# Performance work log

Hardware: AMD Instinct MI355X
Metric: run time of the kernel (lower is better)

## Reference

```python
import jax, jax.numpy as jnp
from jax import lax

D_MODEL = 1024
BATCH = 8
SEQ = 2048
DEPTH = 2
DEC_BATCH = 128
DEC_SEQ = 8
PAST_LEN = 2048

N_MIXERS = 2
N_A = (DEPTH + 1) // 2
N_B = DEPTH // 2
RW_HEAD = 64
RW_HEADS = D_MODEL // RW_HEAD
RW_DECAY_LORA = 64
RW_AAA_LORA = 64
RW_GATE_LORA = 160
RW_GN_EPS = 64e-5
ATT_GROUPS = ((128, 1), (512, 4), (2048, 16))
N_GROUPS = 3
ATT_HEADS = 8
ATT_HEAD_DIM = 64
ATT_WIDTH = ATT_HEADS * ATT_HEAD_DIM
ATT_SCALE = ATT_HEAD_DIM ** -0.5
ROT_DIM = ATT_HEAD_DIM // 4
ROPE_THETA = 500000.0
D_FF = 2816
CONV_W = 3
NORM_EPS = 1e-6
F32 = jnp.float32


def rmsnorm(x, g):
    xf = x.astype(F32)
    y = xf * lax.rsqrt(jnp.mean(xf * xf, axis=-1, keepdims=True) + NORM_EPS)
    return (y * g.astype(F32)).astype(x.dtype)


def rope(x, pos):
    half = ROT_DIM // 2
    inv = jnp.power(ROPE_THETA, -jnp.arange(half, dtype=F32) / half)
    ang = pos.astype(F32)[:, None] * inv[None, :]
    cos = jnp.cos(ang)[None, :, None, :]
    sin = jnp.sin(ang)[None, :, None, :]
    xf = x.astype(F32)
    x1, x2 = xf[..., :half], xf[..., half:ROT_DIM]
    out = jnp.concatenate([x1 * cos - x2 * sin, x2 * cos + x1 * sin, xf[..., ROT_DIM:]], axis=-1)
    return out.astype(x.dtype)


def rwkv7_mix(xn, shift_prev, s0, p):
    (mu, wr, wk, wv, wo, w0, w1, w2, a0, a1, a2, g1, g2, k_k, k_a, r_k, lnx_g, lnx_b) = p
    b, t, d = xn.shape
    h, n = RW_HEADS, RW_HEAD
    prev = jnp.concatenate([shift_prev[:, None, :].astype(xn.dtype), xn[:, :-1]], axis=1)
    xx = prev - xn
    xr, xw, xk, xv, xa, xg = [xn + xx * mu[i] for i in range(6)]
    r = xr @ wr
    k = xk @ wk
    v = xv @ wv
    w = -jax.nn.softplus(-(w0 + jnp.tanh(xw @ w1) @ w2)) - 0.5
    a = jax.nn.sigmoid(a0 + (xa @ a1) @ a2)
    g = jax.nn.sigmoid(xg @ g1) @ g2
    heads = lambda z: z.reshape(b, t, h, n).astype(F32)
    kk = heads(k * k_k)
    kk = kk / jnp.maximum(jnp.linalg.norm(kk, axis=-1, keepdims=True), 1e-12)
    k = k * (1 + (a - 1) * k_a)
    r_h, k_h, v_h, a_h = heads(r), heads(k), heads(v), heads(a)
    decay = jnp.exp(-jnp.exp(heads(w)))

    def step(S, inp):
        r_t, d_t, k_t, v_t, kk_t, a_t = inp
        sk = jnp.einsum('bhvk,bhk->bhv', S, kk_t)
        S = (S * d_t[:, :, None, :] - sk[..., None] * (kk_t * a_t)[:, :, None, :]
             + v_t[..., None] * k_t[:, :, None, :])
        return S, jnp.einsum('bhvk,bhk->bhv', S, r_t)

    tm = lambda z: jnp.swapaxes(z, 0, 1)
    s_fin, ys = lax.scan(step, s0.astype(F32),
                         (tm(r_h), tm(decay), tm(k_h), tm(v_h), tm(kk), tm(a_h)))
    y = tm(ys)
    mean = jnp.mean(y, axis=-1, keepdims=True)
    var = jnp.mean(jnp.square(y - mean), axis=-1, keepdims=True)
    y = ((y - mean) * lax.rsqrt(var + RW_GN_EPS)).reshape(b, t, d) * lnx_g + lnx_b
    bonus = jnp.sum(r_h * k_h * r_k, axis=-1, keepdims=True) * v_h
    y = (y + bonus.reshape(b, t, d)).astype(xn.dtype)
    out = (y * g) @ wo
    return out, xn[:, -1], s_fin.astype(s0.dtype)


def dilated_group_prompt(q, k, v, window, dil):
    b, s, h, e = q.shape
    blk = window // dil
    n_sub = s // dil
    nb = -(-n_sub // blk)
    lp = nb * blk

    def sub(z):
        z = z.reshape(b, n_sub, dil, h, e).transpose(0, 2, 1, 3, 4)
        return jnp.pad(z, ((0, 0), (0, 0), (0, lp - n_sub), (0, 0), (0, 0)))

    def band(z):
        z = jnp.pad(sub(z), ((0, 0), (0, 0), (blk, 0), (0, 0), (0, 0))).reshape(b, dil, nb + 1, blk, h, e)
        return jnp.concatenate([z[:, :, :-1], z[:, :, 1:]], axis=3)

    qb = sub(q).reshape(b, dil, nb, blk, h, e)
    kb, vb = band(k), band(v)
    sc = jnp.einsum('bdnqhe,bdnkhe->bdnqhk', qb, kb, preferred_element_type=F32) * ATT_SCALE
    qi = jnp.arange(blk)[:, None]
    kj = jnp.arange(2 * blk)[None, :]
    dist = qi + blk - kj
    kidx = jnp.arange(nb)[:, None, None] * blk + kj[None] - blk
    valid = (dist >= 0)[None] & (dist <= blk)[None] & (kidx >= 0)
    sc = jnp.where(valid[None, None, :, :, None, :], sc, -jnp.inf)
    lse = jax.nn.logsumexp(sc, axis=-1)
    pr = jnp.exp(sc - lse[..., None])
    o = jnp.einsum('bdnqhk,bdnkhe->bdnqhe', pr, vb.astype(F32))
    o = o.reshape(b, dil, lp, h, e)[:, :, :n_sub].transpose(0, 2, 1, 3, 4).reshape(b, s, h, e)
    lse = lse.reshape(b, dil, lp, h)[:, :, :n_sub].transpose(0, 2, 1, 3).reshape(b, s, h)
    return o, lse


def dilated_group_sample(q, k_all, v_all, window, dil, offset):
    t = q.shape[1]
    nk = window // dil + 1
    idx = offset + jnp.arange(t)[:, None] - dil * jnp.arange(nk)[None, :]
    valid = idx >= 0
    idx = jnp.maximum(idx, 0)
    kg = jnp.take(k_all, idx, axis=1)
    vg = jnp.take(v_all, idx, axis=1)
    sc = jnp.einsum('bthe,btjhe->bthj', q, kg, preferred_element_type=F32) * ATT_SCALE
    sc = jnp.where(valid[None, :, None, :], sc, -jnp.inf)
    lse = jax.nn.logsumexp(sc, axis=-1)
    pr = jnp.exp(sc - lse[..., None])
    o = jnp.einsum('bthj,btjhe->bthe', pr, vg.astype(F32))
    return o, lse


def dilated_attention(xn, pos, bufs, wqkv, wo):
    b, t, _ = xn.shape
    qkv = (xn @ wqkv).reshape(b, t, 3, N_GROUPS, ATT_HEADS, ATT_HEAD_DIM)
    outs, lses, new = [], [], []
    for gi in range(N_GROUPS):
        window, dil = ATT_GROUPS[gi]
        q = rope(qkv[:, :, 0, gi], pos)
        k = rope(qkv[:, :, 1, gi], pos)
        v = qkv[:, :, 2, gi]
        if bufs is None:
            o, lse = dilated_group_prompt(q, k, v, window, dil)
            keep = min(window, t)
            new.append(jnp.stack([k[:, t - keep:], v[:, t - keep:]], axis=2))
        else:
            buf = bufs[gi].astype(k.dtype)
            k_all = jnp.concatenate([buf[:, :, 0], k], axis=1)
            v_all = jnp.concatenate([buf[:, :, 1], v], axis=1)
            o, lse = dilated_group_sample(q, k_all, v_all, window, dil, buf.shape[1])
            new.append(jnp.stack([k, v], axis=2))
        outs.append(o)
        lses.append(lse)
    wts = jax.nn.softmax(jnp.stack(lses), axis=0)
    o = jnp.sum(wts[..., None] * jnp.stack(outs), axis=0)
    y = o.reshape(b, t, ATT_WIDTH).astype(xn.dtype) @ wo
    return y, new


def conv_ffn(xn, prev, wup, cw, cb, wdown):
    t = xn.shape[1]
    hid = xn @ wup
    hp = jnp.concatenate([prev.astype(hid.dtype), hid], axis=1)
    c = cb
    for j in range(CONV_W):
        c = c + hp[:, j:j + t] * cw[j]
    gate, val = jnp.split(c, 2, axis=-1)
    out = (jax.nn.gelu(gate, approximate=True) * val) @ wdown
    return out, hp[:, t:]


def run_trunk(x, pos, shift0, wkv0, kv_bufs, conv0, norm_g, rw, at_wqkv, at_wo, ff):
    new_shift, new_wkv, new_conv = [], [], []
    new_kv = [[], [], []]
    ia = 0
    ib = 0
    for layer in range(DEPTH):
        g = norm_g[layer]
        hn = rmsnorm(x, g[0])
        if layer % N_MIXERS == 0:
            mo, sh, st = rwkv7_mix(hn, shift0[ia], wkv0[ia], [p[ia] for p in rw])
            new_shift.append(sh)
            new_wkv.append(st)
            ia += 1
        else:
            bufs = None if kv_bufs is None else [buf[ib] for buf in kv_bufs]
            mo, kvs = dilated_attention(hn, pos, bufs, at_wqkv[ib], at_wo[ib])
            for gi in range(N_GROUPS):
                new_kv[gi].append(kvs[gi])
            ib += 1
        x = x + rmsnorm(mo, g[1])
        hn = rmsnorm(x, g[2])
        fo, cs = conv_ffn(hn, conv0[layer], ff[0][layer], ff[1][layer], ff[2][layer], ff[3][layer])
        new_conv.append(cs)
        x = x + rmsnorm(fo, g[3])
    kv_out = [jnp.stack(kv) for kv in new_kv]
    return x, jnp.stack(new_shift), jnp.stack(new_wkv), kv_out, jnp.stack(new_conv)


def setup_inputs(seed: int = 0) -> dict:
    key = jax.random.key(seed)
    ks = iter(jax.random.split(key, 64))
    nrm = lambda shape, scale=1.0: jax.random.normal(next(ks), shape, F32) * scale
    D = D_MODEL
    H, N = RW_HEADS, RW_HEAD
    F2 = 2 * D_FF
    wl = [min(w, PAST_LEN) for (w, _) in ATT_GROUPS]
    kvshape = lambda L: (N_B, DEC_BATCH, L, 2, ATT_HEADS, ATT_HEAD_DIM)
    return {
        'x_prompt': nrm((BATCH, SEQ, D)),
        'x_sample': nrm((DEC_BATCH, DEC_SEQ, D)),
        'state_shift': nrm((N_A, DEC_BATCH, D)),
        'state_wkv': nrm((N_A, DEC_BATCH, H, N, N), 0.3),
        'cache_kv_w128': nrm(kvshape(wl[0])),
        'cache_kv_w512': nrm(kvshape(wl[1])),
        'cache_kv_w2048': nrm(kvshape(wl[2])),
        'state_conv': nrm((DEPTH, DEC_BATCH, CONV_W - 1, F2)),
        'norm_g': 1.0 + nrm((DEPTH, 4, D), 0.05),
        'rw_mu': jax.random.uniform(next(ks), (N_A, 6, D), F32),
        'rw_wr': nrm((N_A, D, D), D ** -0.5),
        'rw_wk': nrm((N_A, D, D), D ** -0.5),
        'rw_wv': nrm((N_A, D, D), D ** -0.5),
        'rw_wo': nrm((N_A, D, D), D ** -0.5),
        'rw_w0': nrm((N_A, D), 0.5),
        'rw_w1': nrm((N_A, D, RW_DECAY_LORA), D ** -0.5),
        'rw_w2': nrm((N_A, RW_DECAY_LORA, D), 0.3 * RW_DECAY_LORA ** -0.5),
        'rw_a0': nrm((N_A, D), 0.5),
        'rw_a1': nrm((N_A, D, RW_AAA_LORA), D ** -0.5),
        'rw_a2': nrm((N_A, RW_AAA_LORA, D), 0.3 * RW_AAA_LORA ** -0.5),
        'rw_g1': nrm((N_A, D, RW_GATE_LORA), D ** -0.5),
        'rw_g2': nrm((N_A, RW_GATE_LORA, D), RW_GATE_LORA ** -0.5),
        'rw_kk': 0.85 + nrm((N_A, D), 0.05),
        'rw_ka': 1.0 + nrm((N_A, D), 0.05),
        'rw_rk': nrm((N_A, H, N), 0.1),
        'rw_lnx_g': 1.0 + nrm((N_A, D), 0.05),
        'rw_lnx_b': nrm((N_A, D), 0.02),
        'at_wqkv': nrm((N_B, D, 3 * N_GROUPS * ATT_WIDTH), D ** -0.5),
        'at_wo': nrm((N_B, ATT_WIDTH, D), ATT_WIDTH ** -0.5),
        'ff_wup': nrm((DEPTH, D, F2), D ** -0.5),
        'ff_conv_w': nrm((DEPTH, CONV_W, F2), CONV_W ** -0.5),
        'ff_conv_b': nrm((DEPTH, F2), 0.02),
        'ff_wdown': nrm((DEPTH, D_FF, D), D_FF ** -0.5),
    }


def reference(x_prompt, x_sample, state_shift, state_wkv, cache_kv_w128, cache_kv_w512,
              cache_kv_w2048, state_conv, norm_g, rw_mu, rw_wr, rw_wk, rw_wv, rw_wo,
              rw_w0, rw_w1, rw_w2, rw_a0, rw_a1, rw_a2, rw_g1, rw_g2, rw_kk, rw_ka, rw_rk,
              rw_lnx_g, rw_lnx_b, at_wqkv, at_wo, ff_wup, ff_conv_w, ff_conv_b, ff_wdown):
    rw = (rw_mu, rw_wr, rw_wk, rw_wv, rw_wo, rw_w0, rw_w1, rw_w2, rw_a0, rw_a1, rw_a2,
          rw_g1, rw_g2, rw_kk, rw_ka, rw_rk, rw_lnx_g, rw_lnx_b)
    ff = (ff_wup, ff_conv_w, ff_conv_b, ff_wdown)
    dt = x_prompt.dtype
    bp, tp = x_prompt.shape[0], x_prompt.shape[1]
    ts = x_sample.shape[1]
    pos_p = jnp.arange(tp, dtype=jnp.int32)
    y_prompt, p_shift, p_wkv, p_kv, p_conv = run_trunk(
        x_prompt, pos_p,
        jnp.zeros((N_A, bp, D_MODEL), dt),
        jnp.zeros((N_A, bp, RW_HEADS, RW_HEAD, RW_HEAD), dt),
        None,
# ... rest of the reference not shown
```

## Files before the change

### kernel.hip

```cpp
#include <hip/hip_runtime.h>
#include <cstdio>
#include <cstdint>
namespace pg8 {
#define PG8_LAS __attribute__((address_space(3)))
typedef unsigned short bf16_t;
typedef short bf16x8 __attribute__((ext_vector_type(8)));
typedef float f32x4 __attribute__((ext_vector_type(4)));
typedef float f32x2 __attribute__((ext_vector_type(2)));
typedef unsigned u32x4 __attribute__((ext_vector_type(4)));
typedef unsigned u32x2 __attribute__((ext_vector_type(2)));
constexpr int BM = 256, BK = 64, HALF = 128, HTB = HALF * BK * 2  , STAGE_BYTES = 8 * HTB, NXCD = 8, WGM = 8;

__host__ __device__ __forceinline__ int lds_byte(int r, int c) { const int st = (r >> 4) * 2 + (c >> 5), rr = r & 15, cc = c & 31, ob = rr * 64 + cc * 2; return st * 1024 + (ob ^ (((ob >> 9) & 1) << 5)); }
__host__ __device__ __forceinline__ void stage_rc(int b, int& R, int& C) { const int st = b / 1024, sb = b % 1024, swz = sb ^ (((sb >> 9) & 1) << 5); R = (st >> 1) * 16 + swz / 64; C = (st & 1) * 32 + (swz % 64) / 2; }
__host__ __device__ __forceinline__ int perm32(int rho) { const int n = rho >> 4, i = rho & 15; return 8 * (i >> 2) + 4 * n + (i & 3); }

struct Unit { int pm, pn; };
struct Gemm { const bf16_t* A; const bf16_t* Bt; int M, N, K; size_t a_sel_bytes; };

struct StaticOrder {
    int nM, nN, nwg, G, c;
    __host__ __device__ __forceinline__ void init(int M, int N, int G_, int c_) { nM = M / BM; nN = N / BM; nwg = nM * nN; G = G_; c = c_; }
    __host__ __device__ __forceinline__ bool next(int i, Unit& u) const {
        const long L = (long)i * G + c; if (L >= nwg) return false;
        int wgid = (int)L; { const int q = nwg / NXCD, r = nwg % NXCD, xcd = wgid % NXCD, off = wgid / NXCD; wgid = (xcd < r ? xcd * (q + 1) : r * (q + 1) + (xcd - r) * q) + off; }
        const int nig = WGM * nN, gid = wgid / nig, fm = gid * WGM, gsz = (nM - fm) < WGM ? (nM - fm) : WGM;
        u.pm = fm + ((wgid % nig) % gsz); u.pn = (wgid % nig) / gsz; return true;
    }
    __device__ __forceinline__ void a_ready(const Unit&) const {}
    __device__ __forceinline__ void done(const Unit&) const {}
};

__device__ __forceinline__ unsigned cvt_pk_bf16(float lo, float hi) { unsigned r; asm volatile("v_cvt_pk_bf16_f32 %0, %1, %2" : "=v"(r) : "v"(lo), "v"(hi)); return r; }
__device__ __forceinline__ float fast_tanh(float x) { return 1.0f - 2.0f / (1.0f + __expf(2.0f * x)); }
__device__ __forceinline__ float fast_sigmoid(float x) { return 1.0f / (1.0f + __expf(-x)); }

struct EpiF32 {
    static constexpr bool PERM = false, AFTER_DRAIN = false;
    static __device__ __forceinline__ int asel(int) { return 0; }
    float* C; int ldc;
    __device__ __forceinline__ void operator()(const f32x4 (&acc)[2][2][4][2], const Unit& u, int wr, int wc, int fr, int fq) const {
        const int row0 = u.pm * BM + wr * 64 + fr, col0 = u.pn * BM + wc * 32 + 4 * fq;
#pragma unroll
        for (int ai = 0; ai < 2; ++ai)
#pragma unroll
            for (int m = 0; m < 4; ++m) { float* rowp = C + (size_t)(row0 + ai * HALF + m * 16) * ldc + col0;
#pragma unroll
                for (int bj = 0; bj < 2; ++bj)
#pragma unroll
                    for (int n = 0; n < 2; ++n) *(f32x4*)(rowp + bj * HALF + n * 16) = acc[ai][bj][m][n]; }
    }
};
struct EpiBf16 {
    static constexpr bool PERM = true, AFTER_DRAIN = false;
    static __device__ __forceinline__ int asel(int) { return 0; }
    bf16_t* O; int ldc;
    __device__ __forceinline__ void operator()(const f32x4 (&acc)[2][2][4][2], const Unit& u, int wr, int wc, int fr, int fq) const {
        const int row0 = u.pm * BM + wr * 64 + fr, col0 = u.pn * BM + wc * 32 + 8 * fq;
#pragma unroll
        for (int ai = 0; ai < 2; ++ai)
#pragma unroll
            for (int m = 0; m < 4; ++m) { bf16_t* rowp = O + (size_t)(row0 + ai * HALF + m * 16) * ldc + col0;
#pragma unroll
                for (int bj = 0; bj < 2; ++bj) { const f32x4 v0 = acc[ai][bj][m][0], v1 = acc[ai][bj][m][1];
                    u32x4 w; w.x = cvt_pk_bf16(v0[0], v0[1]); w.y = cvt_pk_bf16(v0[2], v0[3]); w.z = cvt_pk_bf16(v1[0], v1[1]); w.w = cvt_pk_bf16(v1[2], v1[3]);
                    *(u32x4*)(rowp + bj * HALF) = w; } }
    }
};
constexpr size_t RKV_STRIDE = (size_t)17408 * 1024;
// ... 140 lines not shown
                                     : "=&v"(r1[0]), "=&v"(r1[1]), "=&v"(r1[2]), "=&v"(r1[3]), "=&v"(r2[0]), "=&v"(r2[1]), "=&v"(r2[2]), "=&v"(r2[3]) : "v"(a[0]), "v"(a[1]), "v"(a[2]), "v"(a[3]));
                        if (m == 0) { h1 = fr >= 1 ? r1 : e1; h2 = fr >= 2 ? r2 : (fr == 0 ? e2 : e1); }
                        else { h1 = fr >= 1 ? r1 : p1; h2 = fr >= 2 ? r2 : p2; }
                        p1 = r1; p2 = r2;
                        acc[ai][s][m][n] = bb + w0 * h2 + w1 * h1 + w2 * a;
                        __builtin_amdgcn_sched_barrier(0);
                    }
                }
                asm volatile("" ::: "memory"); __builtin_amdgcn_sched_barrier(0);
            }
#pragma unroll
        for (int ai = 0; ai < 2; ++ai)
#pragma unroll
            for (int m = 0; m < 4; ++m) { const int row = row0 + ai * HALF + m * 16; u32x4 o;
                { const f32x4 g = acc[ai][0][m][0], v = acc[ai][1][m][0]; o.x = cvt_pk_bf16(gelu_tanh_f(g[0]) * v[0], gelu_tanh_f(g[1]) * v[1]); o.y = cvt_pk_bf16(gelu_tanh_f(g[2]) * v[2], gelu_tanh_f(g[3]) * v[3]); }
                { const f32x4 g = acc[ai][0][m][1], v = acc[ai][1][m][1]; o.z = cvt_pk_bf16(gelu_tanh_f(g[0]) * v[0], gelu_tanh_f(g[1]) * v[1]); o.w = cvt_pk_bf16(gelu_tanh_f(g[2]) * v[2], gelu_tanh_f(g[3]) * v[3]); }
                *(u32x4*)(ACT + (size_t)row * FFc + cg) = o; }
    }
};
template <class Epi, class Sched, bool ALIGN_EPI = false, bool SP2 = false>
__device__ __forceinline__ void gemm_phase(PG8_LAS unsigned char* lds, const Gemm g, const Sched& S, const Epi& E) {
    const int tid = threadIdx.x, wid = __builtin_amdgcn_readfirstlane(tid >> 6), lane = tid & 63, wr = wid >> 2, wc = wid & 3, fr = lane & 15, fq = lane >> 4;
    int K = g.K; asm volatile("" : "+s"(K));
    const int nt = K / BK;
    unsigned voffA[2], voffB[2];
#pragma unroll
    for (int i = 0; i < 2; ++i) { int R, C; stage_rc(tid * 16 + i * 8192, R, C); const int Rb = Epi::PERM ? ((R & ~31) + perm32(R & 31)) : R;
        voffA[i] = (unsigned)(R * K + C) * 2u; voffB[i] = (unsigned)(Rb * K + C) * 2u; }
    const size_t kstep = (size_t)(BK * 2);
    const size_t hstep = (size_t)HALF * K * 2;
    const size_t tstep = 2 * hstep;
    const unsigned ldsw = (unsigned)wid * 1024u;
    const int aoff = lds_byte(wr * 64 + fr, fq * 8), boff = lds_byte(wc * 32 + fr, fq * 8);
#define PG8_SA(b, h) (((b) * 2 + (h)) * HTB)
#define PG8_SB(b, h) ((4 + (b) * 2 + (h)) * HTB)
#define PG8_STAGE(bufoff, gbase, voff) do { _Pragma("unroll") for (int _i = 0; _i < 2; ++_i) \
        __builtin_amdgcn_global_load_lds((const unsigned*)((const char*)(gbase) + (voff)[_i]), (PG8_LAS unsigned*)(lds + (bufoff) + ldsw + _i * 8192), 16, 0, 0); } while (0)
#define PG8_LDA(dst, b, h) do { _Pragma("unroll") for (int m = 0; m < 4; ++m) _Pragma("unroll") for (int k = 0; k < 2; ++k) dst[m][k] = *(const PG8_LAS bf16x8*)(lds + PG8_SA(b, h) + aoff + m * 2048 + k * 1024); } while (0)
#define PG8_LDB(dst, b, h) do { _Pragma("unroll") for (int n = 0; n < 2; ++n) _Pragma("unroll") for (int k = 0; k < 2; ++k) dst[n][k] = *(const PG8_LAS bf16x8*)(lds + PG8_SB(b, h) + boff + n * 2048 + k * 1024); } while (0)
#define PG8_MMA(ai, bj, At, Bt) do { __builtin_amdgcn_s_setprio(1); _Pragma("unroll") for (int m = 0; m < 4; ++m) _Pragma("unroll") for (int n = 0; n < 2; ++n) _Pragma("unroll") for (int k = 0; k < 2; ++k) \
        acc[ai][bj][m][n] = __builtin_amdgcn_mfma_f32_16x16x32_bf16(Bt[n][k], At[m][k], acc[ai][bj][m][n], 0, 0, 0); __builtin_amdgcn_s_setprio(0); } while (0)
#define PG8_WAIT_V(n) asm volatile("s_waitcnt vmcnt(" #n ")" ::: "memory")
#define PG8_WAIT_L(n) asm volatile("s_waitcnt lgkmcnt(" #n ")" ::: "memory")
#define PG8_BAR __builtin_amdgcn_s_barrier()
#define PG8_SCHED __builtin_amdgcn_sched_barrier(0)
    Unit cur, nxt; int ui = 0;
    if (!S.next(0, cur)) return;
    f32x4 acc[2][2][4][2];
#pragma unroll
    for (int a = 0; a < 2; ++a)
#pragma unroll
        for (int b = 0; b < 2; ++b)
#pragma unroll
            for (int m = 0; m < 4; ++m)
#pragma unroll
                for (int n = 0; n < 2; ++n) acc[a][b][m][n] = (f32x4){0.f, 0.f, 0.f, 0.f};
    bf16x8 At[4][2], B0[2][2], B1[2][2];
    const char* cA = (const char*)g.A + (size_t)Epi::asel(cur.pn) * g.a_sel_bytes + (size_t)cur.pm * tstep; const char* cB = (const char*)g.Bt + (size_t)cur.pn * tstep;
    S.a_ready(cur);
    if constexpr (SP2) {
        PG8_STAGE(PG8_SB(0, 0), cB, voffB); PG8_STAGE(PG8_SB(0, 1), cB + hstep, voffB); PG8_STAGE(PG8_SA(0, 0), cA, voffA); PG8_STAGE(PG8_SA(0, 1), cA + hstep, voffA);
        if (wr == 1) PG8_BAR;
        PG8_WAIT_V(2); PG8_BAR;
        PG8_STAGE(PG8_SB(1, 0), cB + kstep, voffB); PG8_STAGE(PG8_SA(1, 0), cA + kstep, voffA); PG8_STAGE(PG8_SB(1, 1), cB + hstep + kstep, voffB);
        PG8_WAIT_V(6); PG8_BAR;
    } else {
        PG8_STAGE(PG8_SB(0, 0), cB, voffB); PG8_STAGE(PG8_SA(0, 0), cA, voffA); PG8_STAGE(PG8_SB(0, 1), cB + hstep, voffB); PG8_STAGE(PG8_SA(0, 1), cA + hstep, voffA);
        if (wr == 1) PG8_BAR;
        PG8_WAIT_V(4); PG8_BAR;
        PG8_STAGE(PG8_SB(1, 0), cB + kstep, voffB); PG8_STAGE(PG8_SA(1, 0), cA + kstep, voffA); PG8_STAGE(PG8_SB(1, 1), cB + hstep + kstep, voffB);
        PG8_WAIT_V(6); PG8_BAR;
    }
    for (;;) {
        const bool has_next = S.next(ui + 1, nxt);
        const char* nA = has_next ? (const char*)g.A + (size_t)Epi::asel(nxt.pn) * g.a_sel_bytes + (size_t)nxt.pm * tstep : cA; const char* nB = has_next ? (const char*)g.Bt + (size_t)nxt.pn * tstep : cB;
        for (int t = 0; t < nt; t += 2) {
            const bool last = (t == nt - 2);
            const char* a1 = cA + (size_t)(t + 1) * kstep;
            const char* a2 = last ? nA : cA + (size_t)(t + 2) * kstep; const char* b2 = last ? nB : cB + (size_t)(t + 2) * kstep;
            const char* a3 = a2 + kstep; const char* b3 = b2 + kstep;
            if (last && has_next) S.a_ready(nxt);
            if constexpr (SP2) {
            PG8_LDB(B0, 0, 0); PG8_LDB(B1, 0, 1); PG8_SCHED; PG8_LDA(At, 0, 0); PG8_STAGE(PG8_SA(1, 1), a1 + hstep, voffA);
            PG8_WAIT_V(8); PG8_WAIT_L(0); PG8_BAR; PG8_MMA(0, 0, At, B0); PG8_MMA(0, 1, At, B1); PG8_BAR; PG8_SCHED;
            PG8_LDA(At, 0, 1); PG8_STAGE(PG8_SB(0, 0), b2, voffB); PG8_STAGE(PG8_SB(0, 1), b2 + hstep, voffB); PG8_STAGE(PG8_SA(0, 0), a2, voffA);
            PG8_WAIT_V(8); PG8_WAIT_L(0); PG8_BAR; PG8_MMA(1, 0, At, B0); PG8_MMA(1, 1, At, B1); PG8_BAR; PG8_SCHED;
            PG8_LDB(B0, 1, 0); PG8_LDB(B1, 1, 1); PG8_SCHED; PG8_LDA(At, 1, 0); PG8_STAGE(PG8_SA(0, 1), a2 + hstep, voffA);
            PG8_WAIT_V(8); PG8_WAIT_L(0); PG8_BAR; PG8_MMA(0, 0, At, B0); PG8_MMA(0, 1, At, B1); PG8_BAR; PG8_SCHED;
            PG8_LDA(At, 1, 1); PG8_STAGE(PG8_SB(1, 0), b3, voffB); PG8_STAGE(PG8_SB(1, 1), b3 + hstep, voffB); PG8_STAGE(PG8_SA(1, 0), a3, voffA);
            PG8_WAIT_V(8); PG8_WAIT_L(0); PG8_BAR; PG8_MMA(1, 0, At, B0); PG8_MMA(1, 1, At, B1); PG8_BAR; PG8_SCHED;
            } else {
            PG8_LDB(B0, 0, 0); PG8_SCHED; PG8_LDA(At, 0, 0); PG8_STAGE(PG8_SA(1, 1), a1 + hstep, voffA);
            PG8_WAIT_L(8); PG8_BAR; PG8_WAIT_L(0); PG8_MMA(0, 0, At, B0); PG8_BAR; PG8_SCHED;
            PG8_LDB(B1, 0, 1); PG8_STAGE(PG8_SB(0, 0), b2, voffB);
            PG8_BAR; PG8_WAIT_L(0); PG8_MMA(0, 1, At, B1); PG8_BAR;
            PG8_LDA(At, 0, 1); PG8_STAGE(PG8_SA(0, 0), a2, voffA);
            PG8_BAR; PG8_WAIT_L(0); PG8_MMA(1, 0, At, B0); PG8_BAR; PG8_SCHED;
            PG8_STAGE(PG8_SB(0, 1), b2 + hstep, voffB);
// ... 41 lines not shown
using pg8::fast_tanh; using pg8::fast_sigmoid;

constexpr int D = 1024, PB = 8, PT = 2048, SBN = 128, STN = 8;
constexpr int MP = PB * PT, MS = SBN * STN, M = MP + MS;
constexpr int RH = 16, FF = 2816, F2 = 5632, AH = 8, AW = 512, NQKV = 4608;
constexpr float NORM_EPS = 1e-6f, GN_EPS = 64e-5f;
constexpr size_t O_YP = 0, O_YS = O_YP + (size_t)MP * D, O_PSHIFT = O_YS + (size_t)MS * D, O_PWKV = O_PSHIFT + (size_t)PB * D,
    O_PKV128 = O_PWKV + (size_t)PB * RH * 64 * 64, O_PKV512 = O_PKV128 + (size_t)PB * 128 * 1024, O_PKV2048 = O_PKV512 + (size_t)PB * 512 * 1024,
    O_PCONV = O_PKV2048 + (size_t)PB * 2048 * 1024, O_SSHIFT = O_PCONV + (size_t)2 * PB * 2 * F2, O_SWKV = O_SSHIFT + (size_t)SBN * D,
    O_SKV128 = O_SWKV + (size_t)SBN * RH * 64 * 64, O_SKV512 = O_SKV128 + (size_t)SBN * 8 * 1024, O_SKV2048 = O_SKV512 + (size_t)SBN * 8 * 1024,
    O_SCONV = O_SKV2048 + (size_t)SBN * 8 * 1024, O_END = O_SCONV + (size_t)2 * SBN * 2 * F2;
static_assert(O_END == 55107584, "output size");
constexpr size_t MiB = 1u << 20;
constexpr size_t WS_CTL = 0, CTL_ZERO_BYTES = 1 * MiB;
constexpr size_t WS_ROPE = 1 * MiB;
constexpr size_t WS_W1CAT = 2 * MiB, WS_WL2 = 10 * MiB, WS_WORW = 13 * MiB, WS_WUP0 = 15 * MiB, WS_WDN0 = 26 * MiB, WS_WQKV = 32 * MiB, WS_WOAT = 41 * MiB, WS_WUP1 = 42 * MiB, WS_WDN1 = 53 * MiB;
constexpr size_t RB16 = (size_t)M * D * 2, RF32 = (size_t)M * D * 4;
constexpr size_t WS_XM = 64 * MiB;
constexpr size_t WS_R = WS_XM + 6 * RB16, WS_K = WS_R + RF32, WS_V = WS_K + RF32, WS_DC = WS_V + RF32, WS_AA = WS_DC + RF32, WS_GG = WS_AA + RF32;
constexpr size_t WS_L2A = WS_GG + RF32;
constexpr size_t WS_Y = WS_L2A + 13 * MiB, WS_BONUS = WS_Y + RF32, WS_YG = WS_BONUS + 2 * MiB, WS_MO = WS_YG + RB16;
constexpr size_t WS_X1 = WS_MO + RF32, WS_X2 = WS_X1 + RF32, WS_X3 = WS_X2 + RF32, WS_XN = WS_X3 + RF32;
constexpr size_t WS_HID = WS_XN + RB16;
constexpr size_t WS_ACT = WS_HID + (size_t)M * F2 * 2;
constexpr size_t WS_QKV = WS_ACT + (size_t)M * FF * 2;
constexpr size_t WS_OG = WS_QKV + (size_t)M * NQKV * 2;
constexpr size_t WS_LSE = WS_OG + (size_t)3 * M * AW * 2;
constexpr size_t WS_OM = WS_LSE + 2 * MiB;
constexpr size_t WS_END = WS_OM + (size_t)M * AW * 2 + MiB;
static_assert(WS_W1CAT + (size_t)3840 * 1024 * 2 <= WS_WL2 && WS_WL2 + (size_t)3072 * 384 * 2 <= WS_WORW && WS_WUP0 + (size_t)F2 * D * 2 <= WS_WDN0 && WS_WDN0 + (size_t)D * FF * 2 <= WS_WQKV &&
              WS_WQKV + (size_t)NQKV * D * 2 <= WS_WOAT && WS_WUP1 + (size_t)F2 * D * 2 <= WS_WDN1 && WS_WDN1 + (size_t)D * FF * 2 <= WS_XM && (size_t)M * 384 * 2 <= 13 * MiB && (size_t)3 * M * 8 * 4 <= 2 * MiB, "ws map");
constexpr int CW_TMO = 0, CW_BAR = 4096;

constexpr int NWAVES = 8;
constexpr int RING_OFF = 0, RING_BYTES = 131072;
constexpr int LDSCTL_OFF = RING_BYTES, MISC_OFF = LDSCTL_OFF + 320;
constexpr int EX_OFF = MISC_OFF + 128;
constexpr int LDS_BYTES = 147456;

#define GAS __attribute__((address_space(1)))
#define LAS __attribute__((address_space(3)))
typedef unsigned short bf16;
typedef unsigned v4u __attribute__((ext_vector_type(4)));
typedef unsigned v2u __attribute__((ext_vector_type(2)));
typedef float f32x4 __attribute__((ext_vector_type(4)));
typedef float f32x2 __attribute__((ext_vector_type(2)));
// ... 237 lines not shown
        cur = nxt;
    }
#ifdef SCAN_DUP_STEPS
    ((float*)(ws + WS_ACT))[(size_t)C.bid * 512 + C.tid] = dacc + D01.x + D01.y + D23.x + D23.y;
#endif
#undef SC_FETCH
#undef SC_STAGE
#undef SC_STEP
}
__device__ __forceinline__ void scan_post_phase(const Ctx& C, const In& in, unsigned char* ws) {
    const float* Yb = (const float*)(ws + WS_Y); const float* Vb = (const float*)(ws + WS_V); const float* Gb = (const float*)(ws + WS_GG); const float* Bon = (const float*)(ws + WS_BONUS);
    bf16* YG = (bf16*)(ws + WS_YG); const float* lg = in.p[25]; const float* lb = in.p[26];
    for (int m = C.gw; m < M; m += C.NGW) {
#pragma unroll
        for (int j = 0; j < 4; ++j) { const int col = 4 * C.lane + 256 * j, head = 4 * j + (C.lane >> 4); const size_t o = (size_t)m * D + col;
            const f32x4 y = *(const GAS f32x4*)(Yb + o); const float mean = row16_sum((y.x + y.y) + (y.z + y.w)) * (1.f / 64.f);
            const f32x4 d = y - mean; const float var = row16_sum((d.x * d.x + d.y * d.y) + (d.z * d.z + d.w * d.w)) * (1.f / 64.f);
            const float rs = 1.0f / sqrtf(var + GN_EPS), bon = Bon[(size_t)m * 16 + head];
            const f32x4 vv = *(const GAS f32x4*)(Vb + o), gg = *(const GAS f32x4*)(Gb + o), g4 = *(const GAS f32x4*)(lg + col), b4 = *(const GAS f32x4*)(lb + col);
            const f32x4 r = (d * rs * g4 + b4 + vv * bon) * gg;
            v2u w; w.x = pk2(r.x, r.y); w.y = pk2(r.z, r.w); *(GAS v2u*)(YG + o) = w; }
    }
}
__device__ __forceinline__ void rowwise_phase(const Ctx& C, const In& in, const float* xin, const float* mo, const float* g1, float* xout, const float* g2, bf16* xn) {
    for (int m = C.gw; m < M; m += C.NGW) {
        const float* xr = xin ? xin + (size_t)m * D : (m < MP ? in.p[0] + (size_t)m * D : in.p[1] + (size_t)(m - MP) * D);
        f32x4 a[4], x[4]; float ss = 0.f;
#pragma unroll
        for (int j = 0; j < 4; ++j) { a[j] = *(const GAS f32x4*)(mo + (size_t)m * D + 4 * C.lane + 256 * j); x[j] = *(const GAS f32x4*)(xr + 4 * C.lane + 256 * j);
            ss += (a[j].x * a[j].x + a[j].y * a[j].y) + (a[j].z * a[j].z + a[j].w * a[j].w); }
        const float rs = 1.0f / sqrtf(wave_sum(ss) * (1.f / D) + NORM_EPS); float s2 = 0.f;
#pragma unroll
        for (int j = 0; j < 4; ++j) { const int col = 4 * C.lane + 256 * j; x[j] = x[j] + a[j] * rs * *(const GAS f32x4*)(g1 + col);
            *(GAS f32x4*)(xout + (size_t)m * D + col) = x[j]; s2 += (x[j].x * x[j].x + x[j].y * x[j].y) + (x[j].z * x[j].z + x[j].w * x[j].w); }
        if (xn) { const float r2 = 1.0f / sqrtf(wave_sum(s2) * (1.f / D) + NORM_EPS);
#pragma unroll
            for (int j = 0; j < 4; ++j) { const int col = 4 * C.lane + 256 * j; const f32x4 r = x[j] * r2 * *(const GAS f32x4*)(g2 + col);
                v2u w; w.x = pk2(r.x, r.y); w.y = pk2(r.z, r.w); *(GAS v2u*)(xn + (size_t)m * D + col) = w; } }
    }
}
__device__ __forceinline__ float gelu_tanh(float x) { const float u = 0.7978845608028654f * (x + 0.044715f * x * x * x); return 0.5f * x * (1.0f + fast_tanh(u)); }
__device__ __forceinline__ void unpack8(const v4u w, float* f) { f[0] = bflo(w.x); f[1] = bfhi(w.x); f[2] = bflo(w.y); f[3] = bfhi(w.y); f[4] = bflo(w.z); f[5] = bfhi(w.z); f[6] = bflo(w.w); f[7] = bfhi(w.w); }
__device__ __forceinline__ void fixup_phase(const Ctx& C, unsigned char* ws, const float* cw, const float* cb, const float* sc) {
    const float* HALO = (const float*)(ws + WS_HID); const float* RAWS = (const float*)(ws + WS_HID + 8 * MiB); bf16* ACT = (bf16*)(ws + WS_ACT);
    constexpr int NC4 = FF / 4, NPROMPT = 56 * 2 * NC4, NSAMPLE = SBN * 2 * NC4;
    for (int idx = C.bid * 512 + C.tid; idx < NPROMPT + NSAMPLE; idx += C.G * 512) {
        const float *p0[2], *p1[2], *p2[2]; int c; size_t orow;
        if (idx < NPROMPT) { const int q = idx / NC4, r = q & 1, pi = q >> 1, pm = (pi / 7) * 8 + 1 + (pi % 7); c = (idx % NC4) * 4; orow = (size_t)pm * 256 + r;
#pragma unroll
            for (int s = 0; s < 2; ++s) { const size_t co = (size_t)s * FF + c; p0[s] = HALO + ((size_t)pm * 4 + r) * F2 + co;
                p1[s] = HALO + (r == 1 ? ((size_t)pm * 4 + 0) : ((size_t)(pm - 1) * 4 + 3)) * F2 + co; p2[s] = HALO + ((size_t)(pm - 1) * 4 + (r == 0 ? 2 : 3)) * F2 + co; }
        } else { const int q = (idx - NPROMPT) / NC4, t = q & 1, b = q >> 1, rs = b * 8 + t; c = ((idx - NPROMPT) % NC4) * 4; orow = (size_t)MP + rs;
// ... 157 lines not shown
        float a[8], b[8], c[8];
        unpack8(*(const GAS v4u*)(OG + ((size_t)0 * M + m) * AW + 8 * c8), a); unpack8(*(const GAS v4u*)(OG + ((size_t)1 * M + m) * AW + 8 * c8), b); unpack8(*(const GAS v4u*)(OG + ((size_t)2 * M + m) * AW + 8 * c8), c);
        float o[8];
#pragma unroll
        for (int e = 0; e < 8; ++e) o[e] = w0 * a[e] + w1 * b[e] + w2 * c[e];
        v4u w; w.x = pk2(o[0], o[1]); w.y = pk2(o[2], o[3]); w.z = pk2(o[4], o[5]); w.w = pk2(o[6], o[7]);
        *(GAS v4u*)(OM + (size_t)m * AW + 8 * c8) = w; }
}

#ifndef MK_ONE_LAUNCH
#define MK_ONE_LAUNCH 1
#endif
#ifndef REP_MASK
#define REP_MASK 0
#endif
#ifndef ONLY
#define ONLY -1
#endif
constexpr int N_PHASES = 21;
struct Args { In in; float* out; unsigned char* ws; int ph_lo, ph_hi; };
typedef const __attribute__((address_space(4))) In* KIn;
__device__ __forceinline__ KIn launder_kernarg() { unsigned long long p = (unsigned long long)__builtin_amdgcn_kernarg_segment_ptr(); asm volatile("" : "+s"(p)); return (KIn)p; }
#define IN_LOAD() In in; { KIn kp_ = launder_kernarg(); _Pragma("unroll") for (int i_ = 0; i_ < 33; ++i_) in.p[i_] = kp_->p[i_]; }
#define GEMM_PHASE(EPI, Aoff, Boff, Nn, Kk, ASEL, ...) { pg8::Gemm g{(const bf16*)(ws + (Aoff)), (const bf16*)(ws + (Boff)), M, (Nn), (Kk), (ASEL)}; pg8::StaticOrder S; S.init(M, (Nn), C.G, C.bid); \
        pg8::EPI E{__VA_ARGS__}; pg8::gemm_phase<pg8::EPI, pg8::StaticOrder, true, true>(ring, g, S, E); }
#define DOWN_PHASE(Boff, layer) GEMM_PHASE(EpiF32, WS_ACT, Boff, D, FF, 0, (float*)(ws + WS_MO), D)
#define FIX_PHASE(layer) { IN_LOAD(); fixup_phase(C, ws, in.p[30] + (size_t)(layer) * 3 * F2, in.p[31] + (size_t)(layer) * F2, in.p[7] + (size_t)(layer) * SBN * 2 * F2); }
#define UP_PHASE(Boff, layer) { IN_LOAD(); GEMM_PHASE(EpiConv, WS_XN, Boff, F2, D, 0, (bf16*)(ws + WS_ACT), (float*)(ws + WS_HID), (float*)(ws + WS_HID + 8 * MiB), out + O_PCONV + (size_t)(layer) * PB * 2 * F2, out + O_SCONV + (size_t)(layer) * SBN * 2 * F2, \
        in.p[30] + (size_t)(layer) * 3 * F2, in.p[31] + (size_t)(layer) * F2, (LAS float*)(C.lds + EX_OFF)) }

#define PBODY_0 { IN_LOAD(); p0_prologue(C, in, ws, out); }
#define PBODY_1 GEMM_PHASE(EpiG1, WS_XM, WS_W1CAT, 3840, D, RB16, (float*)(ws + WS_R), (bf16*)(ws + WS_L2A))
#define PBODY_2 { IN_LOAD(); GEMM_PHASE(EpiL2, WS_L2A, WS_WL2, 3072, 384, 0, (float*)(ws + WS_DC), in.p[14], in.p[17]) }
#define PBODY_3 { IN_LOAD(); scan_phase(C, in, ws, out); }
#define PBODY_4 { IN_LOAD(); scan_post_phase(C, in, ws); }
#define PBODY_5 GEMM_PHASE(EpiF32, WS_YG, WS_WORW, D, D, 0, (float*)(ws + WS_MO), D)
#define PBODY_6 { IN_LOAD(); rowwise_phase(C, in, nullptr, (const float*)(ws + WS_MO), in.p[8] + 1 * D, (float*)(ws + WS_X1), in.p[8] + 2 * D, (bf16*)(ws + WS_XN)); }
#define PBODY_7 UP_PHASE(WS_WUP0, 0)
#define PBODY_8 FIX_PHASE(0)
#define PBODY_9 DOWN_PHASE(WS_WDN0, 0)
#define PBODY_10 { IN_LOAD(); rowwise_phase(C, in, (const float*)(ws + WS_X1), (const float*)(ws + WS_MO), in.p[8] + 3 * D, (float*)(ws + WS_X2), in.p[8] + 4 * D, (bf16*)(ws + WS_XN)); }
#define PBODY_11 GEMM_PHASE(EpiBf16, WS_XN, WS_WQKV, NQKV, D, 0, (bf16*)(ws + WS_QKV), NQKV)
#define PBODY_12 { IN_LOAD(); rope_phase(C, in, ws, out); }
#define PBODY_13 { attn_phase(C, launder_kernarg(), ws, out); }
#define PBODY_14 { merge_phase(C, ws); }
#define PBODY_15 GEMM_PHASE(EpiF32, WS_OM, WS_WOAT, D, AW, 0, (float*)(ws + WS_MO), D)
#define PBODY_16 { IN_LOAD(); rowwise_phase(C, in, (const float*)(ws + WS_X2), (const float*)(ws + WS_MO), in.p[8] + 5 * D, (float*)(ws + WS_X3), in.p[8] + 6 * D, (bf16*)(ws + WS_XN)); }
#define PBODY_17 UP_PHASE(WS_WUP1, 1)
#define PBODY_18 FIX_PHASE(1)
#define PBODY_19 DOWN_PHASE(WS_WDN1, 1)
#define PBODY_20 { IN_LOAD(); rowwise_phase(C, in, (const float*)(ws + WS_X3), (const float*)(ws + WS_MO), in.p[8] + 7 * D, out + O_YP, nullptr, nullptr); }

__global__ void __launch_bounds__(NWAVES * 64, 2) fwd(Args args) {
    extern __shared__ __attribute__((aligned(16))) unsigned char lds[];
    Ctx C; C.lds = (LAS unsigned char*)lds; C.tid = threadIdx.x; C.lane = C.tid & 63; C.wave = __builtin_amdgcn_readfirstlane(C.tid >> 6);
    C.G = gridDim.x; C.bid = blockIdx.x; C.gw = C.bid * NWAVES + C.wave; C.NGW = C.G * NWAVES;
    unsigned char* ws = args.ws; float* out = args.out;
    volatile LAS unsigned* MISC = (volatile LAS unsigned*)(C.lds + MISC_OFF);
    for (int u = C.tid; u < (LDS_BYTES - LDSCTL_OFF) / 4; u += NWAVES * 64) ((LAS unsigned*)(C.lds + LDSCTL_OFF))[u] = 0u;
    __syncthreads();
    XcdBarrier bar; bar.bar = (unsigned*)(ws + WS_CTL) + CW_BAR; bar.x = 0; bar.st = nullptr;
    const int lo = args.ph_lo, hi = args.ph_hi;
    if (hi - lo > 1) bar = xcd_barrier_post((unsigned*)(ws + WS_CTL) + CW_BAR, MISC + 8);
    LAS unsigned char* ring = C.lds + RING_OFF;
#define IN(k) ((ONLY < 0 || ONLY == (k)) && lo <= (k) && (k) < hi)
#define PHASE(k) if (IN(k)) PBODY_##k if (IN(k) && ((REP_MASK >> (k)) & 1)) { if (hi - lo > 1) xcd_barrier(bar); PBODY_##k } if (IN(k) && IN((k) + 1)) xcd_barrier(bar);
    PHASE(0) PHASE(1) PHASE(2) PHASE(3) PHASE(4) PHASE(5) PHASE(6) PHASE(7) PHASE(8) PHASE(9) PHASE(10) PHASE(11) PHASE(12) PHASE(13) PHASE(14) PHASE(15) PHASE(16) PHASE(17) PHASE(18) PHASE(19) PHASE(20)
#undef IN
#undef PHASE
}

extern "C" void kernel_launch(void* const* d_in, const int* in_sizes, int n_in, void* d_out, int out_size, void* d_ws, size_t ws_size, hipStream_t stream) {
    static int grid = 0;
    if (grid == 0) {
// ... 21 lines not shown
```

Measured before the change: 2.584 ms.

## Split-K the decode-row tiles of the D-output GEMMs into slab partials

For the GEMMs that produce D-wide outputs (RWKV out-proj, attention out-proj, FFN down), the 1024 decode rows beyond the prompt no longer form ordinary full-K tiles. Their 16 tiles are instead split along K into 256-wide slabs that extra work units run in parallel, each writing fp32 partials to a new workspace region. The following rowwise norm phase sums the slabs for those rows. The aim is to spread the tail tiles across more workgroups and reduce load imbalance at the end of the phase, at the cost of extra fp32 partial traffic and a reduction loop in the rowwise phase.

```diff
diff --git a/kernel.hip b/kernel.hip
--- a/kernel.hip
+++ b/kernel.hip
@@ -15,17 +15,29 @@
 __host__ __device__ __forceinline__ void stage_rc(int b, int& R, int& C) { const int st = b / 1024, sb = b % 1024, swz = sb ^ (((sb >> 9) & 1) << 5); R = (st >> 1) * 16 + swz / 64; C = (st & 1) * 32 + (swz % 64) / 2; }
 __host__ __device__ __forceinline__ int perm32(int rho) { const int n = rho >> 4, i = rho & 15; return 8 * (i >> 2) + 4 * n + (i & 3); }
 
-struct Unit { int pm, pn; };
+struct Unit { int pm, pn, kt0, nkt, slab; };
 struct Gemm { const bf16_t* A; const bf16_t* Bt; int M, N, K; size_t a_sel_bytes; };
 
 struct StaticOrder {
-    int nM, nN, nwg, G, c;
-    __host__ __device__ __forceinline__ void init(int M, int N, int G_, int c_) { nM = M / BM; nN = N / BM; nwg = nM * nN; G = G_; c = c_; }
+    int nM, nN, nwg, G, c, KT;
+    __host__ __device__ __forceinline__ void init(int M, int N, int G_, int c_, int K) { nM = M / BM; nN = N / BM; nwg = nM * nN; G = G_; c = c_; KT = K / BK; }
     __host__ __device__ __forceinline__ bool next(int i, Unit& u) const {
         const long L = (long)i * G + c; if (L >= nwg) return false;
         int wgid = (int)L; { const int q = nwg / NXCD, r = nwg % NXCD, xcd = wgid % NXCD, off = wgid / NXCD; wgid = (xcd < r ? xcd * (q + 1) : r * (q + 1) + (xcd - r) * q) + off; }
         const int nig = WGM * nN, gid = wgid / nig, fm = gid * WGM, gsz = (nM - fm) < WGM ? (nM - fm) : WGM;
-        u.pm = fm + ((wgid % nig) % gsz); u.pn = (wgid % nig) / gsz; return true;
+        u.pm = fm + ((wgid % nig) % gsz); u.pn = (wgid % nig) / gsz; u.kt0 = 0; u.nkt = KT; u.slab = -1; return true;
+    }
+    __device__ __forceinline__ void a_ready(const Unit&) const {}
+    __device__ __forceinline__ void done(const Unit&) const {}
+};
+struct SplitOrder {
+    StaticOrder P; int nsl, G, c;
+    __host__ __device__ __forceinline__ void init(int G_, int c_, int K) { P.init(64 * BM, 1024, G_, c_, K); G = G_; c = c_; nsl = K / (4 * BK); }
+    __host__ __device__ __forceinline__ bool next(int i, Unit& u) const {
+        const int nreg = c < P.nwg ? (P.nwg - c + G - 1) / G : 0;
+        if (i < nreg) return P.next(i, u);
+        const int j = (i - nreg) * G + c; if (j >= 16 * nsl) return false;
+        const int su = j / nsl, sl = j % nsl; u.pm = 64 + (su >> 2); u.pn = su & 3; u.kt0 = 4 * sl; u.nkt = 4; u.slab = sl; return true;
     }
     __device__ __forceinline__ void a_ready(const Unit&) const {}
     __device__ __forceinline__ void done(const Unit&) const {}
@@ -45,6 +57,23 @@
         for (int ai = 0; ai < 2; ++ai)
 #pragma unroll
             for (int m = 0; m < 4; ++m) { float* rowp = C + (size_t)(row0 + ai * HALF + m * 16) * ldc + col0;
+#pragma unroll
+                for (int bj = 0; bj < 2; ++bj)
+#pragma unroll
+                    for (int n = 0; n < 2; ++n) *(f32x4*)(rowp + bj * HALF + n * 16) = acc[ai][bj][m][n]; }
+    }
+};
+struct EpiF32S {
+    static constexpr bool PERM = false, AFTER_DRAIN = false;
+    static __device__ __forceinline__ int asel(int) { return 0; }
+    float* C; float* SLAB;
+    __device__ __forceinline__ void operator()(const f32x4 (&acc)[2][2][4][2], const Unit& u, int wr, int wc, int fr, int fq) const {
+        const int row0 = u.pm * BM + wr * 64 + fr, col0 = u.pn * BM + wc * 32 + 4 * fq;
+        float* base = u.slab < 0 ? C + (size_t)row0 * 1024 + col0 : SLAB + ((size_t)u.slab * 1024 + (row0 - 16384)) * 1024 + col0;
+#pragma unroll
+        for (int ai = 0; ai < 2; ++ai)
+#pragma unroll
+            for (int m = 0; m < 4; ++m) { float* rowp = base + (size_t)(ai * HALF + m * 16) * 1024;
 #pragma unroll
                 for (int bj = 0; bj < 2; ++bj)
 #pragma unroll
@@ -231,7 +260,6 @@
 __device__ __forceinline__ void gemm_phase(PG8_LAS unsigned char* lds, const Gemm g, const Sched& S, const Epi& E) {
     const int tid = threadIdx.x, wid = __builtin_amdgcn_readfirstlane(tid >> 6), lane = tid & 63, wr = wid >> 2, wc = wid & 3, fr = lane & 15, fq = lane >> 4;
     int K = g.K; asm volatile("" : "+s"(K));
-    const int nt = K / BK;
     unsigned voffA[2], voffB[2];
 #pragma unroll
     for (int i = 0; i < 2; ++i) { int R, C; stage_rc(tid * 16 + i * 8192, R, C); const int Rb = Epi::PERM ? ((R & ~31) + perm32(R & 31)) : R;
@@ -265,7 +293,7 @@
 #pragma unroll
                 for (int n = 0; n < 2; ++n) acc[a][b][m][n] = (f32x4){0.f, 0.f, 0.f, 0.f};
     bf16x8 At[4][2], B0[2][2], B1[2][2];
-    const char* cA = (const char*)g.A + (size_t)Epi::asel(cur.pn) * g.a_sel_bytes + (size_t)cur.pm * tstep; const char* cB = (const char*)g.Bt + (size_t)cur.pn * tstep;
+    const char* cA = (const char*)g.A + (size_t)Epi::asel(cur.pn) * g.a_sel_bytes + (size_t)cur.pm * tstep + (size_t)cur.kt0 * kstep; const char* cB = (const char*)g.Bt + (size_t)cur.pn * tstep + (size_t)cur.kt0 * kstep;
     S.a_ready(cur);
     if constexpr (SP2) {
         PG8_STAGE(PG8_SB(0, 0), cB, voffB); PG8_STAGE(PG8_SB(0, 1), cB + hstep, voffB); PG8_STAGE(PG8_SA(0, 0), cA, voffA); PG8_STAGE(PG8_SA(0, 1), cA + hstep, voffA);
@@ -282,7 +310,8 @@
     }
     for (;;) {
         const bool has_next = S.next(ui + 1, nxt);
-        const char* nA = has_next ? (const char*)g.A + (size_t)Epi::asel(nxt.pn) * g.a_sel_bytes + (size_t)nxt.pm * tstep : cA; const char* nB = has_next ? (const char*)g.Bt + (size_t)nxt.pn * tstep : cB;
+        const char* nA = has_next ? (const char*)g.A + (size_t)Epi::asel(nxt.pn) * g.a_sel_bytes + (size_t)nxt.pm * tstep + (size_t)nxt.kt0 * kstep : cA; const char* nB = has_next ? (const char*)g.Bt + (size_t)nxt.pn * tstep + (size_t)nxt.kt0 * kstep : cB;
+        int nt = cur.nkt; asm volatile("" : "+s"(nt));
         for (int t = 0; t < nt; t += 2) {
             const bool last = (t == nt - 2);
             const char* a1 = cA + (size_t)(t + 1) * kstep;
@@ -370,6 +399,7 @@
 constexpr size_t WS_Y = WS_L2A + 13 * MiB, WS_BONUS = WS_Y + RF32, WS_YG = WS_BONUS + 2 * MiB, WS_MO = WS_YG + RB16;
 constexpr size_t WS_X1 = WS_MO + RF32, WS_X2 = WS_X1 + RF32, WS_X3 = WS_X2 + RF32, WS_XN = WS_X3 + RF32;
 constexpr size_t WS_HID = WS_XN + RB16;
+constexpr size_t WS_SLAB = WS_HID + 32 * MiB;
 constexpr size_t WS_ACT = WS_HID + (size_t)M * F2 * 2;
 constexpr size_t WS_QKV = WS_ACT + (size_t)M * FF * 2;
 constexpr size_t WS_OG = WS_QKV + (size_t)M * NQKV * 2;
@@ -653,12 +683,16 @@
             v2u w; w.x = pk2(r.x, r.y); w.y = pk2(r.z, r.w); *(GAS v2u*)(YG + o) = w; }
     }
 }
-__device__ __forceinline__ void rowwise_phase(const Ctx& C, const In& in, const float* xin, const float* mo, const float* g1, float* xout, const float* g2, bf16* xn) {
+__device__ __forceinline__ void rowwise_phase(const Ctx& C, const In& in, const float* xin, const float* mo, const float* g1, float* xout, const float* g2, bf16* xn, int nsl) {
+    const float* SLAB = (const float*)(mo) + ((ptrdiff_t)WS_SLAB - (ptrdiff_t)WS_MO) / 4;
     for (int m = C.gw; m < M; m += C.NGW) {
         const float* xr = xin ? xin + (size_t)m * D : (m < MP ? in.p[0] + (size_t)m * D : in.p[1] + (size_t)(m - MP) * D);
         f32x4 a[4], x[4]; float ss = 0.f;
 #pragma unroll
-        for (int j = 0; j < 4; ++j) { a[j] = *(const GAS f32x4*)(mo + (size_t)m * D + 4 * C.lane + 256 * j); x[j] = *(const GAS f32x4*)(xr + 4 * C.lane + 256 * j);
+        for (int j = 0; j < 4; ++j) {
+            if (m < MP) a[j] = *(const GAS f32x4*)(mo + (size_t)m * D + 4 * C.lane + 256 * j);
+            else { a[j] = (f32x4){0.f, 0.f, 0.f, 0.f}; for (int s = 0; s < nsl; ++s) a[j] = a[j] + *(const GAS f32x4*)(SLAB + ((size_t)s * 1024 + (m - MP)) * D + 4 * C.lane + 256 * j); }
+            x[j] = *(const GAS f32x4*)(xr + 4 * C.lane + 256 * j);
             ss += (a[j].x * a[j].x + a[j].y * a[j].y) + (a[j].z * a[j].z + a[j].w * a[j].w); }
         const float rs = 1.0f / sqrtf(wave_sum(ss) * (1.f / D) + NORM_EPS); float s2 = 0.f;
 #pragma unroll
@@ -862,9 +896,11 @@
 typedef const __attribute__((address_space(4))) In* KIn;
 __device__ __forceinline__ KIn launder_kernarg() { unsigned long long p = (unsigned long long)__builtin_amdgcn_kernarg_segment_ptr(); asm volatile("" : "+s"(p)); return (KIn)p; }
 #define IN_LOAD() In in; { KIn kp_ = launder_kernarg(); _Pragma("unroll") for (int i_ = 0; i_ < 33; ++i_) in.p[i_] = kp_->p[i_]; }
-#define GEMM_PHASE(EPI, Aoff, Boff, Nn, Kk, ASEL, ...) { pg8::Gemm g{(const bf16*)(ws + (Aoff)), (const bf16*)(ws + (Boff)), M, (Nn), (Kk), (ASEL)}; pg8::StaticOrder S; S.init(M, (Nn), C.G, C.bid); \
+#define GEMM_PHASE(EPI, Aoff, Boff, Nn, Kk, ASEL, ...) { pg8::Gemm g{(const bf16*)(ws + (Aoff)), (const bf16*)(ws + (Boff)), M, (Nn), (Kk), (ASEL)}; pg8::StaticOrder S; S.init(M, (Nn), C.G, C.bid, (Kk)); \
         pg8::EPI E{__VA_ARGS__}; pg8::gemm_phase<pg8::EPI, pg8::StaticOrder, true, true>(ring, g, S, E); }
-#define DOWN_PHASE(Boff, layer) GEMM_PHASE(EpiF32, WS_ACT, Boff, D, FF, 0, (float*)(ws + WS_MO), D)
+#define SPLIT_PHASE(Aoff, Boff, Kk) { pg8::Gemm g{(const bf16*)(ws + (Aoff)), (const bf16*)(ws + (Boff)), M, D, (Kk), 0}; pg8::SplitOrder S; S.init(C.G, C.bid, (Kk)); \
+        pg8::EpiF32S E{(float*)(ws + WS_MO), (float*)(ws + WS_SLAB)}; pg8::gemm_phase<pg8::EpiF32S, pg8::SplitOrder, true, true>(ring, g, S, E); }
+#define DOWN_PHASE(Boff, layer) SPLIT_PHASE(WS_ACT, Boff, FF)
 #define FIX_PHASE(layer) { IN_LOAD(); fixup_phase(C, ws, in.p[30] + (size_t)(layer) * 3 * F2, in.p[31] + (size_t)(layer) * F2, in.p[7] + (size_t)(layer) * SBN * 2 * F2); }
 #define UP_PHASE(Boff, layer) { IN_LOAD(); GEMM_PHASE(EpiConv, WS_XN, Boff, F2, D, 0, (bf16*)(ws + WS_ACT), (float*)(ws + WS_HID), (float*)(ws + WS_HID + 8 * MiB), out + O_PCONV + (size_t)(layer) * PB * 2 * F2, out + O_SCONV + (size_t)(layer) * SBN * 2 * F2, \
         in.p[30] + (size_t)(layer) * 3 * F2, in.p[31] + (size_t)(layer) * F2, (LAS float*)(C.lds + EX_OFF)) }
@@ -874,22 +910,22 @@
 #define PBODY_2 { IN_LOAD(); GEMM_PHASE(EpiL2, WS_L2A, WS_WL2, 3072, 384, 0, (float*)(ws + WS_DC), in.p[14], in.p[17]) }
 #define PBODY_3 { IN_LOAD(); scan_phase(C, in, ws, out); }
 #define PBODY_4 { IN_LOAD(); scan_post_phase(C, in, ws); }
-#define PBODY_5 GEMM_PHASE(EpiF32, WS_YG, WS_WORW, D, D, 0, (float*)(ws + WS_MO), D)
-#define PBODY_6 { IN_LOAD(); rowwise_phase(C, in, nullptr, (const float*)(ws + WS_MO), in.p[8] + 1 * D, (float*)(ws + WS_X1), in.p[8] + 2 * D, (bf16*)(ws + WS_XN)); }
+#define PBODY_5 SPLIT_PHASE(WS_YG, WS_WORW, D)
+#define PBODY_6 { IN_LOAD(); rowwise_phase(C, in, nullptr, (const float*)(ws + WS_MO), in.p[8] + 1 * D, (float*)(ws + WS_X1), in.p[8] + 2 * D, (bf16*)(ws + WS_XN), D / 256); }
 #define PBODY_7 UP_PHASE(WS_WUP0, 0)
 #define PBODY_8 FIX_PHASE(0)
 #define PBODY_9 DOWN_PHASE(WS_WDN0, 0)
-#define PBODY_10 { IN_LOAD(); rowwise_phase(C, in, (const float*)(ws + WS_X1), (const float*)(ws + WS_MO), in.p[8] + 3 * D, (float*)(ws + WS_X2), in.p[8] + 4 * D, (bf16*)(ws + WS_XN)); }
+#define PBODY_10 { IN_LOAD(); rowwise_phase(C, in, (const float*)(ws + WS_X1), (const float*)(ws + WS_MO), in.p[8] + 3 * D, (float*)(ws + WS_X2), in.p[8] + 4 * D, (bf16*)(ws + WS_XN), FF / 256); }
 #define PBODY_11 GEMM_PHASE(EpiBf16, WS_XN, WS_WQKV, NQKV, D, 0, (bf16*)(ws + WS_QKV), NQKV)
 #define PBODY_12 { IN_LOAD(); rope_phase(C, in, ws, out); }
 #define PBODY_13 { attn_phase(C, launder_kernarg(), ws, out); }
 #define PBODY_14 { merge_phase(C, ws); }
-#define PBODY_15 GEMM_PHASE(EpiF32, WS_OM, WS_WOAT, D, AW, 0, (float*)(ws + WS_MO), D)
-#define PBODY_16 { IN_LOAD(); rowwise_phase(C, in, (const float*)(ws + WS_X2), (const float*)(ws + WS_MO), in.p[8] + 5 * D, (float*)(ws + WS_X3), in.p[8] + 6 * D, (bf16*)(ws + WS_XN)); }
+#define PBODY_15 SPLIT_PHASE(WS_OM, WS_WOAT, AW)
+#define PBODY_16 { IN_LOAD(); rowwise_phase(C, in, (const float*)(ws + WS_X2), (const float*)(ws + WS_MO), in.p[8] + 5 * D, (float*)(ws + WS_X3), in.p[8] + 6 * D, (bf16*)(ws + WS_XN), AW / 256); }
 #define PBODY_17 UP_PHASE(WS_WUP1, 1)
 #define PBODY_18 FIX_PHASE(1)
 #define PBODY_19 DOWN_PHASE(WS_WDN1, 1)
-#define PBODY_20 { IN_LOAD(); rowwise_phase(C, in, (const float*)(ws + WS_X3), (const float*)(ws + WS_MO), in.p[8] + 7 * D, out + O_YP, nullptr, nullptr); }
+#define PBODY_20 { IN_LOAD(); rowwise_phase(C, in, (const float*)(ws + WS_X3), (const float*)(ws + WS_MO), in.p[8] + 7 * D, out + O_YP, nullptr, nullptr, FF / 256); }
 
 __global__ void __launch_bounds__(NWAVES * 64, 2) fwd(Args args) {
     extern __shared__ __attribute__((aligned(16))) unsigned char lds[];
```

Result: no change. 2.534 ms (-1.9%).
